# Performance work log

Measured on AMD Instinct MI355X. Metric: run time of the kernel, lower is better.

The kernel has to match this reference:

```python
import jax, jax.numpy as jnp
from jax import lax

D_MODEL = 1024
BATCH = 2
SEQ = 16384
DEPTH = 2
DEC_BATCH = 32
DEC_SEQ = 64
PAST_LEN = 1024

CHUNK = 64
N_MEM = 256
EPS = 1e-6
MLA_HEADS = 8
Q_RANK = 256
KV_RANK = 128
NOPE_DIM = 64
ROPE_DIM = 32
QK_DIM = NOPE_DIM + ROPE_DIM
V_DIM = 64
ROPE_THETA = 10000.0
MLA_SCALE = QK_DIM ** -0.5
Q_BLOCK = 128
ML_HEADS = 4
ML_DH = 128
ML_WIDTH = ML_HEADS * ML_DH
CONV_W = 4
XA_HEADS = 4
XA_DH = D_MODEL // XA_HEADS
XA_SCALE = XA_DH ** -0.5
D_FF = 4 * D_MODEL
OFF_QA = 0
OFF_KVA = OFF_QA + Q_RANK
OFF_KR = OFF_KVA + KV_RANK
OFF_MQK = OFF_KR + ROPE_DIM
OFF_MV = OFF_MQK + 2 * ML_WIDTH
OFF_MI = OFF_MV + ML_WIDTH
OFF_MF = OFF_MI + ML_HEADS
OFF_MO = OFF_MF + ML_HEADS
IN_COLS = OFF_MO + ML_WIDTH


f32 = jnp.float32


def rmsnorm(x, g):
    x32 = x.astype(f32)
    y = x32 * lax.rsqrt(jnp.mean(x32 * x32, axis=-1, keepdims=True) + EPS)
    return (y * g.astype(f32)).astype(x.dtype)


def apply_rope(x, pos):
    half = ROPE_DIM // 2
    inv_freq = ROPE_THETA ** (-jnp.arange(half, dtype=f32) / half)
    ang = pos.astype(f32)[:, None] * inv_freq[None, :]
    ang = ang.reshape(ang.shape[:1] + (1,) * (x.ndim - 3) + (half,))
    cos, sin = jnp.cos(ang), jnp.sin(ang)
    x32 = x.astype(f32)
    x1, x2 = x32[..., :half], x32[..., half:]
    return jnp.concatenate([x1 * cos - x2 * sin, x1 * sin + x2 * cos], axis=-1).astype(x.dtype)


def causal_conv(x, buf, w, b):
    S = x.shape[1]
    xp = jnp.concatenate([buf.astype(x.dtype), x], axis=1)
    y = b + sum(xp[:, j:j + S] * w[j] for j in range(CONV_W))
    return jax.nn.silu(y), xp[:, S:]


def softmax_attend(q, k, v, mask, scale):
    s = jnp.einsum('bqhd,bkhd->bhqk', q.astype(f32), k.astype(f32)) * scale
    if mask is not None:
        s = jnp.where(mask, s, -jnp.inf)
    p = jax.nn.softmax(s, axis=-1)
    return jnp.einsum('bhqk,bkhd->bqhd', p, v.astype(f32)).astype(v.dtype)


def split_projections(p, pos, conv_buf, P):
    B, S, _ = p.shape
    q_lat = rmsnorm(p[..., OFF_QA:OFF_KVA], P['g_qa'])
    q = (q_lat @ P['w_q_up']).reshape(B, S, MLA_HEADS, QK_DIM)
    q = jnp.concatenate([q[..., :NOPE_DIM], apply_rope(q[..., NOPE_DIM:], pos)], axis=-1)
    q = rmsnorm(q, P['g_qnorm'])
    c_kv = rmsnorm(p[..., OFF_KVA:OFF_KR], P['g_kva'])
    k_rope = apply_rope(p[..., OFF_KR:OFF_MQK], pos)
    qk, new_buf = causal_conv(p[..., OFF_MQK:OFF_MV], conv_buf, P['w_conv'], P['b_conv'])
    mq = qk[..., :ML_WIDTH].reshape(B, S, ML_HEADS, ML_DH)
    mk = qk[..., ML_WIDTH:].reshape(B, S, ML_HEADS, ML_DH) * (ML_DH ** -0.5)
    mv = p[..., OFF_MV:OFF_MI].reshape(B, S, ML_HEADS, ML_DH)
    ig = (p[..., OFF_MI:OFF_MF] + P['b_igate']).astype(f32)
    logf = jax.nn.log_sigmoid((p[..., OFF_MF:OFF_MO] + P['b_fgate']).astype(f32))
    og = jax.nn.sigmoid(p[..., OFF_MO:IN_COLS])
    return q, c_kv, k_rope, mq, mk, mv, ig, logf, og, new_buf


def mla_kv(c_kv, k_rope, P):
    B, T, _ = c_kv.shape
    kv = (c_kv @ P['w_kv_up']).reshape(B, T, MLA_HEADS, NOPE_DIM + V_DIM)
    k_r = jnp.broadcast_to(k_rope[:, :, None, :], (B, T, MLA_HEADS, ROPE_DIM))
    k = rmsnorm(jnp.concatenate([kv[..., :NOPE_DIM], k_r], axis=-1), P['g_knorm'])
    return k, kv[..., NOPE_DIM:]


def mla_prompt(q, k, v):
    B, S = q.shape[:2]
    nb = S // Q_BLOCK
    qb = jnp.moveaxis(q.reshape(B, nb, Q_BLOCK, MLA_HEADS, QK_DIM), 1, 0)
    k_chunk = jnp.arange(S) // CHUNK

    def block(args):
        qi, bi = args
        q_chunk = (bi * Q_BLOCK + jnp.arange(Q_BLOCK)) // CHUNK
        mask = k_chunk[None, :] <= q_chunk[:, None]
        return softmax_attend(qi, k, v, mask, MLA_SCALE)

    o = lax.map(block, (qb, jnp.arange(nb)))
    return jnp.moveaxis(o, 0, 1).reshape(B, S, MLA_HEADS * V_DIM)


def mlstm_chunk(state, q, k, v, ig, logf):
    C, n, m = state
    q, k, v = (jnp.swapaxes(a, 1, 2) for a in (q, k, v))
    ig, logf = jnp.swapaxes(ig, 1, 2), jnp.swapaxes(logf, 1, 2)
    L = q.shape[2]
    b = jnp.cumsum(logf, axis=-1)
    causal = jnp.tril(jnp.ones((L, L), dtype=bool))
    d = jnp.where(causal, b[..., :, None] - b[..., None, :] + ig[..., None, :], -jnp.inf)
    inter = b + m[..., None]
    m_t = jnp.maximum(inter, jnp.max(d, axis=-1))
    w = jnp.exp(d - m_t[..., None])
    a_inter = jnp.exp(inter - m_t)
    sqk = jnp.einsum('bhtd,bhsd->bhts', q, k) * w
    num = a_inter[..., None] * jnp.einsum('bhtd,bhde->bhte', q, C) + jnp.einsum('bhts,bhse->bhte', sqk, v)
    qn = a_inter * jnp.einsum('bhtd,bhd->bht', q, n) + jnp.sum(sqk, axis=-1)
    h = num / jnp.maximum(jnp.abs(qn), jnp.exp(-m_t))[..., None]
    b_last = b[..., -1]
    m_end = m_t[..., -1]
    decay = jnp.exp(b_last + m - m_end)
    wk = jnp.exp(b_last[..., None] - b + ig - m_end[..., None])
    C_new = decay[..., None, None] * C + jnp.einsum('bhs,bhsd,bhse->bhde', wk, k, v)
    n_new = decay[..., None] * n + jnp.einsum('bhs,bhsd->bhd', wk, k)
    return jnp.swapaxes(h, 1, 2), (C_new, n_new, m_end)


def mlstm_prompt(mq, mk, mv, ig, logf):
    B, S = mq.shape[:2]
    nc = S // CHUNK

    def to_chunks(a):
        return jnp.moveaxis(a.astype(f32).reshape((B, nc, CHUNK) + a.shape[2:]), 1, 0)

    init = (jnp.zeros((B, ML_HEADS, ML_DH, ML_DH), f32),
            jnp.zeros((B, ML_HEADS, ML_DH), f32),
            jnp.zeros((B, ML_HEADS), f32))

    def step(carry, xs):
        h, carry = mlstm_chunk(carry, *xs)
        return carry, h

    st, h = lax.scan(step, init, tuple(to_chunks(a) for a in (mq, mk, mv, ig, logf)))
    return jnp.moveaxis(h, 0, 1).reshape(B, S, ML_HEADS, ML_DH), st


def mem_kv(mem, P):
    B = mem.shape[0]
    hm = rmsnorm(mem, P['g_mem'])
    k = rmsnorm((hm @ P['w_xk']).reshape(B, N_MEM, XA_HEADS, XA_DH), P['g_xk'])
    v = (hm @ P['w_xv']).reshape(B, N_MEM, XA_HEADS, XA_DH)
    return k, v


def run_layer(x, pos, conv_buf, mlstm_state, past_ckv, past_krope, mem_k, mem_v, P, prompt):
    B, S, _ = x.shape
    p = rmsnorm(x, P['g_mix']) @ P['w_in']
    q, c_kv, k_rope, mq, mk, mv, ig, logf, og, new_buf = split_projections(p, pos, conv_buf, P)
    if prompt:
        k, v = mla_kv(c_kv, k_rope, P)
        a = mla_prompt(q, k, v)
        hm, st = mlstm_prompt(mq, mk, mv, ig, logf)
    else:
        k, v = mla_kv(jnp.concatenate([past_ckv.astype(c_kv.dtype), c_kv], axis=1),
                      jnp.concatenate([past_krope.astype(k_rope.dtype), k_rope], axis=1), P)
        a = softmax_attend(q, k, v, None, MLA_SCALE).reshape(B, S, MLA_HEADS * V_DIM)
        hm, st = mlstm_chunk(tuple(s.astype(f32) for s in mlstm_state),
                             mq.astype(f32), mk.astype(f32), mv.astype(f32), ig, logf)
    hm = rmsnorm(hm.astype(x.dtype), P['g_mhead']).reshape(B, S, ML_WIDTH) * og
    x = x + jnp.concatenate([a, hm], axis=-1) @ P['w_out']
    hx = rmsnorm(x, P['g_xattn'])
    qx = rmsnorm((hx @ P['w_xq']).reshape(B, S, XA_HEADS, XA_DH), P['g_xq'])
    ox = softmax_attend(qx, mem_k, mem_v, None, XA_SCALE).reshape(B, S, D_MODEL)
    x = x + ox @ P['w_xo']
    hf = rmsnorm(x, P['g_mlp'])
    x = x + jnp.square(jax.nn.relu(hf @ P['w_ff1'])) @ P['w_ff2']
    C, n, m = st
    return x, (c_kv, k_rope, C, n, m, new_buf)


def setup_inputs(seed: int = 0) -> dict:
    key = jax.random.key(seed)
    ks = iter(jax.random.split(key, 64))
    L = DEPTH

    def nrm(shape, scale=1.0):
        return jax.random.normal(next(ks), shape, f32) * scale

    def gain(shape):
        return 1.0 + nrm(shape, 0.01)

    return {
        'x_prompt': nrm((BATCH, SEQ, D_MODEL)),
        'x_sample': nrm((DEC_BATCH, DEC_SEQ, D_MODEL)),
        'cache_mla_ckv': nrm((L, DEC_BATCH, PAST_LEN, KV_RANK)),
        'cache_mla_krope': nrm((L, DEC_BATCH, PAST_LEN, ROPE_DIM)),
        'state_mlstm_C': nrm((L, DEC_BATCH, ML_HEADS, ML_DH, ML_DH), 0.05),
        'state_mlstm_n': nrm((L, DEC_BATCH, ML_HEADS, ML_DH), 0.5),
        'state_mlstm_m': nrm((L, DEC_BATCH, ML_HEADS), 0.5),
        'state_mlstm_conv': nrm((L, DEC_BATCH, CONV_W - 1, 2 * ML_WIDTH)),
        'cache_mem_k': nrm((L, DEC_BATCH, N_MEM, XA_HEADS, XA_DH)),
        'cache_mem_v': nrm((L, DEC_BATCH, N_MEM, XA_HEADS, XA_DH)),
        'mem_prompt': nrm((BATCH, N_MEM, D_MODEL)),
        'g_mix': gain((L, D_MODEL)),
        'w_in': nrm((L, D_MODEL, IN_COLS), D_MODEL ** -0.5),
        'g_qa': gain((L, Q_RANK)),
        'w_q_up': nrm((L, Q_RANK, MLA_HEADS * QK_DIM), Q_RANK ** -0.5),
        'g_qnorm': gain((L, QK_DIM)),
        'g_kva': gain((L, KV_RANK)),
        'w_kv_up': nrm((L, KV_RANK, MLA_HEADS * (NOPE_DIM + V_DIM)), KV_RANK ** -0.5),
        'g_knorm': gain((L, QK_DIM)),
        'w_conv': nrm((L, CONV_W, 2 * ML_WIDTH), 0.5),
        'b_conv': nrm((L, 2 * ML_WIDTH), 0.02),
        'b_igate': nrm((L, ML_HEADS), 0.1),
        'b_fgate': jnp.linspace(3.0, 6.0, ML_HEADS, dtype=f32)[None, :] + nrm((L, ML_HEADS), 0.01),
        'g_mhead': gain((L, ML_HEADS, ML_DH)),
        'w_out': nrm((L, D_MODEL, D_MODEL), D_MODEL ** -0.5),
        'g_xattn': gain((L, D_MODEL)),
        'g_mem': gain((L, D_MODEL)),
        'w_xq': nrm((L, D_MODEL, D_MODEL), D_MODEL ** -0.5),
        'w_xk': nrm((L, D_MODEL, D_MODEL), D_MODEL ** -0.5),
        'w_xv': nrm((L, D_MODEL, D_MODEL), D_MODEL ** -0.5),
        'g_xq': gain((L, XA_DH)),
        'g_xk': gain((L, XA_DH)),
        'w_xo': nrm((L, D_MODEL, D_MODEL), D_MODEL ** -0.5),
        'g_mlp': gain((L, D_MODEL)),
        'w_ff1': nrm((L, D_MODEL, D_FF), D_MODEL ** -0.5),
        'w_ff2': nrm((L, D_FF, D_MODEL), D_FF ** -0.5),
    }


def reference(x_prompt, x_sample, cache_mla_ckv, cache_mla_krope, state_mlstm_C, state_mlstm_n,
              state_mlstm_m, state_mlstm_conv, cache_mem_k, cache_mem_v, mem_prompt,
              g_mix, w_in, g_qa, w_q_up, g_qnorm, g_kva, w_kv_up, g_knorm, w_conv, b_conv,
              b_igate, b_fgate, g_mhead, w_out, g_xattn, g_mem, w_xq, w_xk, w_xv, g_xq, g_xk,
# ... rest of the reference not shown
```

## Files before the change

### kernel.hip

```cpp
#include <hip/hip_runtime.h>
#include <hip/hip_cooperative_groups.h>
#include <stdint.h>
#include <stdio.h>
namespace cg = cooperative_groups;

typedef unsigned short u16;
typedef short bf16x8 __attribute__((ext_vector_type(8)));
typedef short s16x4 __attribute__((ext_vector_type(4)));
typedef float f32x16 __attribute__((ext_vector_type(16)));
typedef __bf16 bfv2 __attribute__((ext_vector_type(2)));
typedef float fv2 __attribute__((ext_vector_type(2)));
typedef unsigned u32x4 __attribute__((ext_vector_type(4)));
#define DI __device__ __forceinline__
#define MFMA(a, b, c) __builtin_amdgcn_mfma_f32_32x32x16_bf16((a), (b), (c), 0, 0, 0)

constexpr int NP = 32768;
constexpr int NS = 2048;
constexpr int NTOK = NP + NS;
constexpr int NROWS = NP + 32 * 1088;
constexpr int INC = 2472;
constexpr float EPS = 1e-6f;
constexpr float LOG2E = 1.4426950408889634f;
constexpr int NITEM = 2048 + 128;
constexpr int LDA = 1088;
// ... 157 lines not shown
            const unsigned tg = og / nx;
            if (og + 1u == (tg + 1u) * nx) xb_add(&bar[XB_TOPGEN], 1u);
            else XB_SPIN(xb_ld(&bar[XB_TOPGEN]) == tg, bar);
            __builtin_amdgcn_fence(__ATOMIC_ACQUIRE, "agent");
            xb_add(&bar[XB_XGEN(b.x)], 1u);
            asm volatile("s_waitcnt vmcnt(0)" ::: "memory");
        } else {
            XB_SPIN(xb_ld(&bar[XB_XGEN(b.x)]) == gen, bar);
            __builtin_amdgcn_fence(__ATOMIC_ACQUIRE, "agent");
            asm volatile("s_waitcnt vmcnt(0)" ::: "memory");
        }
    }
    __syncthreads();
}


struct Sched { int xg, xi, ok; };
DI int tidx() { int t = (int)threadIdx.x; asm volatile("" : "+v"(t)); return t; }
DI unsigned pk2(float a, float b) { fv2 v = {a, b}; bfv2 r = __builtin_convertvector(v, bfv2); return __builtin_bit_cast(unsigned, r); }
DI u16 f2bf(float a) { return (u16)(pk2(a, 0.f) & 0xffffu); }
DI float bf2f(u16 v) { return __uint_as_float(((unsigned)v) << 16); }
DI float bflo(unsigned v) { return __uint_as_float(v << 16); }
DI float bfhi(unsigned v) { return __uint_as_float(v & 0xffff0000u); }
DI int crow(int i, int h) { return (i & 3) + 8 * (i >> 2) + 4 * h; }
DI float xhalf_max(float v) {
  unsigned u = __float_as_uint(v);
  auto rr = __builtin_amdgcn_permlane32_swap(u, u, false, false);
  return fmaxf(__uint_as_float(rr[0]), __uint_as_float(rr[1]));
}
DI float xhalf_sum(float v) {
  unsigned u = __float_as_uint(v);
  auto rr = __builtin_amdgcn_permlane32_swap(u, u, false, false);
  return __uint_as_float(rr[0]) + __uint_as_float(rr[1]);
}
DI float wave_sum(float v) {
#pragma unroll
  for (int o = 32; o >= 1; o >>= 1) v += __shfl_xor(v, o);
  return v;
}
DI float wave_max(float v) {
#pragma unroll
  for (int o = 32; o >= 1; o >>= 1) v = fmaxf(v, __shfl_xor(v, o));
  return v;
}
DI void unpack8(uint4 v, float (&x)[8]) {
  x[0] = bflo(v.x); x[1] = bfhi(v.x); x[2] = bflo(v.y); x[3] = bfhi(v.y);
  x[4] = bflo(v.z); x[5] = bfhi(v.z); x[6] = bflo(v.w); x[7] = bfhi(v.w);
}
DI uint4 pack8(const float (&x)[8]) {
  uint4 v; v.x = pk2(x[0], x[1]); v.y = pk2(x[2], x[3]); v.z = pk2(x[4], x[5]); v.w = pk2(x[6], x[7]); return v;
}
DI u16* wsb(const Params& p, size_t off) { return (u16*)(p.ws + off); }
DI float* wsf(const Params& p, size_t off) { return (float*)(p.ws + off); }
DI const float* xrow(const Params& p, int l, int tok) {
  if (l == 0) return tok < NP ? p.x_prompt + (size_t)tok * 1024 : p.x_sample + (size_t)(tok - NP) * 1024;
  return p.out + (size_t)tok * 1024;
}
DI int tok_pos(int tok) { return tok < NP ? (tok & 16383) : 1024 + ((tok - NP) & 63); }

template <int TM, int TN>
DI void gemm_mainloop(const u16* __restrict__ A, long lda, const u16* __restrict__ Bt, long ldb, int K, char* smem,
                      f32x16 (&acc)[TM][TN]) {
  constexpr int BM = 64 * TM, BN = 64 * TN, LD = 72;
  u16* sA = (u16*)smem;
  u16* sB = sA + 2 * BM * LD;
  const int tid = tidx(), lane = tid & 63, w = tid >> 6, r = lane & 31, h = lane >> 5;
  const int wm = w >> 1, wn = w & 1;
  constexpr int NA = BM / 32, NB = BN / 32;
  u32x4 ra[NA], rb[NB];
#pragma unroll
  for (int tm = 0; tm < TM; tm++)
#pragma unroll
    for (int tn = 0; tn < TN; tn++)
#pragma unroll
      for (int i = 0; i < 16; i++) acc[tm][tn][i] = 0.f;
  const int nk = K / 64;
  const int lrow = tid >> 3, lch = (tid & 7) * 8;
  const u16* gA = A + (long)lrow * lda + lch;
  const u16* gB = Bt + (long)lrow * ldb + lch;
  const int soff = lrow * LD + lch;
#define GEMM_GLOAD(k0)                                                                   \
  {                                                                                      \
    _Pragma("unroll") for (int i = 0; i < NA; i++) ra[i] = *(const u32x4*)(gA + (long)(32 * i) * lda + (k0)); \
    _Pragma("unroll") for (int i = 0; i < NB; i++) rb[i] = *(const u32x4*)(gB + (long)(32 * i) * ldb + (k0)); \
  }
#define GEMM_SSTORE(buf)                                                                 \
  {                                                                                      \
    _Pragma("unroll") for (int i = 0; i < NA; i++) *(u32x4*)(sA + (buf) * BM * LD + soff + 32 * i * LD) = ra[i]; \
    _Pragma("unroll") for (int i = 0; i < NB; i++) *(u32x4*)(sB + (buf) * BN * LD + soff + 32 * i * LD) = rb[i]; \
  }
  GEMM_GLOAD(0)
  __syncthreads();
  GEMM_SSTORE(0)
  if (nk > 1) GEMM_GLOAD(64)
  __syncthreads();
  for (int kt = 0; kt < nk; kt++) {
    const int buf = kt & 1;
    const u16* cA = sA + buf * BM * LD + (wm * 32 * TM + r) * LD + h * 8;
    const u16* cB = sB + buf * BN * LD + (wn * 32 * TN + r) * LD + h * 8;
    bf16x8 af[TM], bfr[TN];
#pragma unroll
    for (int tm = 0; tm < TM; tm++) af[tm] = *(const bf16x8*)(cA + tm * 32 * LD);
#pragma unroll
    for (int tn = 0; tn < TN; tn++) bfr[tn] = *(const bf16x8*)(cB + tn * 32 * LD);
    if (kt + 1 < nk) GEMM_SSTORE(buf ^ 1)
    __builtin_amdgcn_sched_barrier(0);
// ... 53 lines not shown
}

struct EpiStoreBf16 {
  static constexpr int PAD = 4;
  u16* out; long ldo; int nmax; float* gates;
  DI void operator()(const float* Ct, int ldc, int m0, int n0, int tid, int bm) const {
#pragma unroll 4
    for (int it = 0; it < bm / 16; it++) {
      int id = tid + 256 * it; int row = id >> 4, c8 = (id & 15) * 8;
      int n = n0 + c8;
      if (n < nmax) {
        const float* c = Ct + row * ldc + c8;
        float4 a = *(const float4*)c, b = *(const float4*)(c + 4);
        uint4 v; v.x = pk2(a.x, a.y); v.y = pk2(a.z, a.w); v.z = pk2(b.x, b.y); v.w = pk2(b.z, b.w);
        *(uint4*)(out + (long)(m0 + row) * ldo + n) = v;
        if (gates != nullptr && n == 1952) {
          float* g = gates + (long)(m0 + row) * 8;
          *(float4*)g = a; *(float4*)(g + 4) = b;
        }
      }
    }
  }
};
struct EpiRelu2 {
  static constexpr int PAD = 4;
  u16* out; long ldo;
  DI void operator()(const float* Ct, int ldc, int m0, int n0, int tid, int bm) const {
#pragma unroll 4
    for (int it = 0; it < bm / 16; it++) {
      int id = tid + 256 * it; int row = id >> 4, c8 = (id & 15) * 8;
      const float* c = Ct + row * ldc + c8;
      float x[8];
#pragma unroll
      for (int j = 0; j < 8; j++) { float v = fmaxf(c[j], 0.f); x[j] = v * v; }
      *(uint4*)(out + (long)(m0 + row) * ldo + n0 + c8) = pack8(x);
    }
  }
};
struct EpiF32 {
  static constexpr int PAD = 4;
  float* out; long ldo;
  DI void operator()(const float* Ct, int ldc, int m0, int n0, int tid, int bm) const {
#pragma unroll 4
    for (int it = 0; it < bm / 16; it++) {
      int id = tid + 256 * it; int row = id >> 4, c8 = (id & 15) * 8;
      const float* c = Ct + row * ldc + c8;
      float* o = out + (long)(m0 + row) * ldo + n0 + c8;
      *(float4*)o = *(const float4*)c; *(float4*)(o + 4) = *(const float4*)(c + 4);
    }
  }
};
struct EpiRes {
  static constexpr int PAD = 4;
  const float* src0; const float* src1; float* dst;
  DI void operator()(const float* Ct, int ldc, int m0, int n0, int tid, int bm) const {
#pragma unroll 4
    for (int it = 0; it < bm / 16; it++) {
      int id = tid + 256 * it; int row = id >> 4, c8 = (id & 15) * 8;
      int m = m0 + row;
      const float* s = (m < NP ? src0 + (size_t)m * 1024 : src1 + (size_t)(m - NP) * 1024) + n0 + c8;
      const float* c = Ct + row * ldc + c8;
      float4 a = *(const float4*)c, b = *(const float4*)(c + 4);
      float4 sa = *(const float4*)s, sb = *(const float4*)(s + 4);
      a.x += sa.x; a.y += sa.y; a.z += sa.z; a.w += sa.w; b.x += sb.x; b.y += sb.y; b.z += sb.z; b.w += sb.w;
      float* o = dst + (size_t)m * 1024 + n0 + c8;
      *(float4*)o = a; *(float4*)(o + 4) = b;
    }
  }
};
struct EpiQ {
  static constexpr int PAD = 1;
  u16* q; const float* rq; const float2* rope; const float* g;
  DI void operator()(const float* Ct, int ldc, int m0, int n0, int tid, int bm) const {
    float* r2s = (float*)((char*)Ct + 60000);
    {
      const int row = tid >> 2, hh = (tid >> 1) & 1, half = tid & 1; const int m = m0 + row;
      const float* c = Ct + row * ldc + hh * 96 + half * 48;
      float ss = 0.f;
#pragma unroll 8
      for (int d = 0; d < 48; d++) ss += c[d] * c[d];
      ss += __shfl_xor(ss, 1);
      const float rqv = rq[m];
      ss *= rqv * rqv;
      if (half == 0) r2s[row * 2 + hh] = rsqrtf(ss * (1.f / 96.f) + EPS) * rqv * (0.10206207261596575f * LOG2E);
    }
    __syncthreads();
#pragma unroll
    for (int it = 0; it < 6; it++) {
      const int id = tid + 256 * it; const int row = id / 24, cc = id % 24; const int hh = cc / 12, c8 = cc % 12;
      const int m = m0 + row;
      const float* c = Ct + row * ldc + hh * 96;
      const float r2 = r2s[row * 2 + hh];
      float x[8];
      if (c8 < 8) {
#pragma unroll
        for (int jj = 0; jj < 8; jj++) x[jj] = c[c8 * 8 + jj] * r2 * g[c8 * 8 + jj];
      } else {
        const int half = c8 & 1;
        const bool second = c8 >= 10;
        const float2* tab = rope + (size_t)tok_pos(m) * 16 + half * 8;
#pragma unroll
        for (int jj = 0; jj < 8; jj++) {
          const int i = half * 8 + jj;
          const float a = c[64 + i], b = c[80 + i]; const float2 cs = tab[jj];
          const float v = second ? (a * cs.y + b * cs.x) : (a * cs.x - b * cs.y);
          x[jj] = v * r2 * g[(second ? 80 : 64) + i];
        }
      }
      *(uint4*)(q + (size_t)m * 768 + n0 + cc * 8) = pack8(x);
    }
  }
};
struct EpiKV {
  static constexpr int PAD = 1;
  u16* Kb; u16* Vt; const float* krope; const float* g;
  DI void operator()(const float* Ct, int ldc, int m0, int n0, int tid, int bm) const {
    const int hd = n0 >> 7;
#pragma unroll
    for (int it = 0; it < 4; it++) {
// ... 296 lines not shown
          pb[qh] = __builtin_bit_cast(bf16x8, pp);
        }
#pragma unroll
        for (int et = 0; et < 2; et++) {
          bf16x8 a = *(const bf16x8*)(cV + et * 32 * LDV + sub * 32 + st * 16);
          o[0][et] = MFMA(a, pb[0], o[0][et]);
          o[1][et] = MFMA(a, pb[1], o[1][et]);
        }
      }
  };
  __syncthreads();
  gload(0);
  sstore(0);
  __syncthreads();
  for (int t = 0; t < ntb; t++) {
    const bool more = (t + 1 < ntb);
    if (more) gload(t + 1);
    __builtin_amdgcn_sched_barrier(0);
    if (t < ntw) { __builtin_amdgcn_s_setprio(1); compute(t & 1); __builtin_amdgcn_s_setprio(0); }
    if (more) sstore((t + 1) & 1);
    __syncthreads();
  }
#pragma unroll
  for (int qh = 0; qh < 2; qh++) {
    const float inv = __builtin_amdgcn_rcpf(xhalf_sum(lrun[qh]));
    u16* Orow = Obase + (long)(qh * 32 + r) * LDA;
#pragma unroll
    for (int et = 0; et < 2; et++)
#pragma unroll
      for (int g = 0; g < 4; g++) {
        uint2 v;
        v.x = pk2(o[qh][et][4 * g + 0] * inv, o[qh][et][4 * g + 1] * inv);
        v.y = pk2(o[qh][et][4 * g + 2] * inv, o[qh][et][4 * g + 3] * inv);
        *(uint2*)(Orow + et * 32 + 8 * g + 4 * h) = v;
      }
  }
}

DI void norm_row_wave(const float* src, u16* dst, int lane) {
  float4 v[4]; float ss = 0.f;
#pragma unroll
  for (int i = 0; i < 4; i++) { v[i] = *(const float4*)(src + i * 256 + lane * 4); ss += v[i].x * v[i].x + v[i].y * v[i].y + v[i].z * v[i].z + v[i].w * v[i].w; }
  ss = wave_sum(ss);
  float rr = rsqrtf(ss * (1.f / 1024.f) + EPS);
#pragma unroll
  for (int i = 0; i < 4; i++) {
    uint2 o; o.x = pk2(v[i].x * rr, v[i].y * rr); o.y = pk2(v[i].z * rr, v[i].w * rr);
    *(uint2*)(dst + i * 256 + lane * 4) = o;
  }
}

DI void phase_norm(const Params& p, int l) {
  const int lane = tidx() & 63, w = tidx() >> 6;
  u16* act = wsb(p, WS_ACT);
  for (int t = blockIdx.x * 4 + w; t < NTOK; t += gridDim.x * 4) norm_row_wave(xrow(p, l, t), act + (size_t)t * LDA, lane);
}

DI void wtile(const float* src, const float* gain, int K, int N, u16* dst, int ldd, int k0, int n0, char* smem) {
  u16* T = (u16*)smem;
  const int tid = tidx();
  __syncthreads();
  {
    const int nn = tid & 63, kk0 = tid >> 6;
    const int n = n0 + nn;
#pragma unroll 4
    for (int i = 0; i < 16; i++) {
      int kk = kk0 + 4 * i;
      float v = 0.f;
      if (n < N) { v = src[(size_t)(k0 + kk) * N + n]; if (gain) v *= gain[k0 + kk]; }
      T[nn * 72 + kk] = f2bf(v);
    }
  }
  __syncthreads();
  {
    const int nn = tid >> 2, kq = tid & 3;
    const uint4* s = (const uint4*)(T + nn * 72 + kq * 16);
    uint4* d = (uint4*)(dst + (size_t)(n0 + nn) * ldd + k0 + kq * 16);
    d[0] = s[0]; d[1] = s[1];
  }
}

DI void phase_prep(const Params& p, char* smem) {
  const int tid = tidx(), lane = tid & 63, w = tid >> 6;
  for (int t = blockIdx.x; t < 2 * 4048; t += gridDim.x) {
    int l = t / 4048, u = t % 4048;
    const float* src; const float* gain = nullptr; int K, N, Npad; size_t doff; int ldd = LDW;
    if (u < 640) { src = p.w_in + (size_t)l * 1024 * INC; gain = p.g_mix + l * 1024; K = 1024; N = INC; Npad = 2560; doff = W_IN; }
    else if (u < 688) { u -= 640; src = p.w_q_up + (size_t)l * 256 * 768; gain = p.g_qa + l * 256; K = 256; N = 768; Npad = 768; doff = W_Q; ldd = LDWQ; }
    else if (u < 720) { u -= 688; src = p.w_kv_up + (size_t)l * 128 * 1024; K = 128; N = 1024; Npad = 1024; doff = W_KV; ldd = LDWKV; }
    else if (u < 976) { u -= 720; src = p.w_out + (size_t)l * 1048576; K = 1024; N = 1024; Npad = 1024; doff = W_OUT; }
    else if (u < 1232) { u -= 976; src = p.w_xq + (size_t)l * 1048576; gain = p.g_xattn + l * 1024; K = 1024; N = 1024; Npad = 1024; doff = W_XQ; }
    else if (u < 1488) { u -= 1232; src = p.w_xk + (size_t)l * 1048576; gain = p.g_mem + l * 1024; K = 1024; N = 1024; Npad = 1024; doff = W_XK; }
    else if (u < 1744) { u -= 1488; src = p.w_xv + (size_t)l * 1048576; gain = p.g_mem + l * 1024; K = 1024; N = 1024; Npad = 1024; doff = W_XV; }
    else if (u < 2000) { u -= 1744; src = p.w_xo + (size_t)l * 1048576; K = 1024; N = 1024; Npad = 1024; doff = W_XO; }
    else if (u < 3024) { u -= 2000; src = p.w_ff1 + (size_t)l * 4194304; gain = p.g_mlp + l * 1024; K = 1024; N = 4096; Npad = 4096; doff = W_FF1; }
    else { u -= 3024; src = p.w_ff2 + (size_t)l * 4194304; K = 4096; N = 1024; Npad = 1024; doff = W_FF2; ldd = LDW2; }
    int nt = Npad / 64;
    int kt = u / nt, ntile = u % nt;
    wtile(src, gain, K, N, wsb(p, WS_W) + (size_t)l * W_LAYER + doff, ldd, kt * 64, ntile * 64, smem);
  }
  float2* tab = (float2*)(p.ws + WS_ROPE);
  for (int t = blockIdx.x; t < 1024; t += gridDim.x) {
    int idx = t * 256 + tid; int pos = idx >> 4, i = idx & 15;
    float inv_freq = __builtin_amdgcn_exp2f(-(float)i * 0.830482023721841f);
    float ang = (float)pos * inv_freq;
    double rev = (double)ang * 0.15915494309189535;
    rev -= rint(rev);
    float fr = (float)rev;
    tab[idx] = make_float2(__builtin_amdgcn_cosf(fr), __builtin_amdgcn_sinf(fr));
  }
  u16* hm = wsb(p, WS_HM);
  for (int t = blockIdx.x * 4 + w; t < 512; t += gridDim.x * 4) norm_row_wave(p.mem_prompt + (size_t)t * 1024, hm + (size_t)t * LDA, lane);
  phase_norm(p, 0);
}

template <class Epi>
DI void phase_gemm128(const Sched& sc, const u16* A, long lda, const u16* Bt, long ldb, int K, int MT, int NT, int SN, char* smem, const Epi& epi);
DI void phase_inproj(const Params& p, const Sched& sc, int l, char* smem) {
  const u16* W = wsb(p, WS_W) + (size_t)l * W_LAYER;
  {
    EpiStoreBf16 epi{wsb(p, WS_BIG + B_P), INC, INC, wsf(p, WS_GATES)};
    phase_gemm128(sc, wsb(p, WS_ACT), LDA, W + W_IN, LDW, 1024, 272, 20, 4, smem, epi);
  }
  if (l == 0) {
    for (int u = blockIdx.x; u < 128; u += gridDim.x) {
      int l2 = u >> 6, which = (u >> 5) & 1, mt = (u >> 3) & 3, nt = u & 7;
      const u16* W2 = wsb(p, WS_W) + (size_t)l2 * W_LAYER + (which ? W_XV : W_XK);
      EpiF32 epi{p.out + (which ? O_PMEMV : O_PMEMK) + (size_t)l2 * 524288, 1024};
      gemm_tile<2, 2>(wsb(p, WS_HM), LDA, W2, LDW, 1024, mt * 128, nt * 128, smem, epi);
    }
  }
}

DI void post_token(const Params& p, int l, int tok, int lane) {
  const u16* pr = wsb(p, WS_BIG + B_P) + (size_t)tok * INC;
  {
    uint2 q4 = *(const uint2*)(pr + lane * 4);
    float a = bflo(q4.x), b = bfhi(q4.x), c = bflo(q4.y), d = bfhi(q4.y);
    float ss = wave_sum(a * a + b * b + c * c + d * d);
    if (lane == 0) wsf(p, WS_RQ)[tok] = rsqrtf(ss * (1.f / 256.f) + EPS);
  }
  const bool prompt = tok < NP;
  int b, s, row, pos; float* ckv_out; float* kr_out;
  if (prompt) {
    b = tok >> 14; s = tok & 16383; row = tok; pos = s;
    ckv_out = p.out + O_PCKV + ((size_t)(l * 2 + b) * 16384 + s) * 128;
    kr_out = p.out + O_PKROPE + ((size_t)(l * 2 + b) * 16384 + s) * 32;
  } else {
    int t2 = tok - NP; b = t2 >> 6; s = t2 & 63; row = NP + b * 1088 + 1024 + s; pos = 1024 + s;
    ckv_out = p.out + O_SCKV + ((size_t)(l * 32 + b) * 64 + s) * 128;
    kr_out = p.out + O_SKROPE + ((size_t)(l * 32 + b) * 64 + s) * 32;
  }
  {
    unsigned c2 = *(const unsigned*)(pr + 256 + lane * 2);
    float c0 = bflo(c2), c1 = bfhi(c2);
    float ss = wave_sum(c0 * c0 + c1 * c1);
    float rr = rsqrtf(ss * (1.f / 128.f) + EPS);
    float o0 = c0 * rr * p.g_kva[l * 128 + lane * 2], o1 = c1 * rr * p.g_kva[l * 128 + lane * 2 + 1];
    *(float2*)(ckv_out + lane * 2) = make_float2(o0, o1);
    *(unsigned*)(wsb(p, WS_CKV) + (size_t)row * 128 + lane * 2) = pk2(o0, o1);
  }
  if (lane < 16) {
    float x1 = bf2f(pr[384 + lane]), x2 = bf2f(pr[400 + lane]);
    float2 cs = ((const float2*)(p.ws + WS_ROPE))[(size_t)pos * 16 + lane];
    float o1 = x1 * cs.x - x2 * cs.y, o2 = x1 * cs.y + x2 * cs.x;
    kr_out[lane] = o1; kr_out[16 + lane] = o2;
    float* ka = wsf(p, WS_KROPE) + (size_t)row * 32;
    ka[lane] = o1; ka[16 + lane] = o2;
  }
  const int S = prompt ? 16384 : 64;
  if (s >= S - 3) {
    int j = s - (S - 3);
    float* dst = prompt ? p.out + O_PCONV + ((size_t)(l * 2 + b) * 3 + j) * 1024 : p.out + O_SCONV + ((size_t)(l * 32 + b) * 3 + j) * 1024;
#pragma unroll 4
    for (int i = 0; i < 16; i++) dst[lane + 64 * i] = bf2f(pr[416 + lane + 64 * i]);
// ... 304 lines not shown
#pragma unroll 8
    for (int s = 0; s < 64; s++) rs += bf2f(pr[s]);
    const u16* qr = sQ + tid * 136;
#pragma unroll 8
    for (int d = 0; d < 128; d++) qd += bf2f(qr[d]) * sn[d];
    float qn = sa[tid] * qd + rs;
    sinv[tid] = __builtin_amdgcn_rcpf(fmaxf(fabsf(qn), sden[tid]));
  }
  const int tq = w & 1, eb = (w >> 1) * 2;
  f32x16 a1[2], a2[2];
#pragma unroll
  for (int et = 0; et < 2; et++)
#pragma unroll
    for (int i = 0; i < 16; i++) { a1[et][i] = 0.f; a2[et][i] = 0.f; }
  const u16* slot = wsb(p, WS_BIG + B_ST) + (size_t)item * 16384;
#pragma unroll
  for (int ks = 0; ks < 8; ks++) {
    bf16x8 a = *(const bf16x8*)(sQ + (tq * 32 + r) * 136 + ks * 16 + h * 8);
#pragma unroll
    for (int et = 0; et < 2; et++) {
      bf16x8 b = *(const bf16x8*)(slot + ((eb + et) * 32 + r) * 128 + ks * 16 + h * 8);
      a1[et] = MFMA(a, b, a1[et]);
    }
  }
#pragma unroll
  for (int ks = 0; ks < 4; ks++) {
    bf16x8 a = *(const bf16x8*)(sP + (tq * 32 + r) * 72 + ks * 16 + h * 8);
#pragma unroll
    for (int et = 0; et < 2; et++) {
      bf16x8 b = *(const bf16x8*)(sVt + ((eb + et) * 32 + r) * 72 + ks * 16 + h * 8);
      a2[et] = MFMA(a, b, a2[et]);
    }
  }
  __syncthreads();
#pragma unroll
  for (int et = 0; et < 2; et++)
#pragma unroll
    for (int i = 0; i < 16; i++) {
      int t = tq * 32 + crow(i, h);
      sH[t * 132 + (eb + et) * 32 + r] = (sa[t] * a1[et][i] + a2[et][i]) * sinv[t];
    }
  __syncthreads();
  {
    const int t = tid >> 2, part = tid & 3;
    const float* hr = sH + t * 132 + part * 32;
    float ss = 0.f;
#pragma unroll 8
    for (int j = 0; j < 32; j++) ss += hr[j] * hr[j];
    ss += __shfl_xor(ss, 1); ss += __shfl_xor(ss, 2);
    const float rr = rsqrtf(ss * (1.f / 128.f) + EPS);
    const int tok = ci.tok0 + t;
    const u16* og = wsb(p, WS_BIG + B_P) + (size_t)tok * INC + 1960 + ci.h * 128 + part * 32;
    const float* gm = p.g_mhead + (size_t)l * 512 + ci.h * 128 + part * 32;
    u16* o = wsb(p, WS_ACT) + (size_t)tok * LDA + 512 + ci.h * 128 + part * 32;
#pragma unroll
    for (int c8 = 0; c8 < 4; c8++) {
      float gv[8], x[8];
      unpack8(*(const uint4*)(og + c8 * 8), gv);
#pragma unroll
      for (int j = 0; j < 8; j++) x[j] = hr[c8 * 8 + j] * rr * gm[c8 * 8 + j] * __builtin_amdgcn_rcpf(1.f + __expf(-gv[j]));
      *(uint4*)(o + c8 * 8) = pack8(x);
    }
  }
}

DI void xkv_item(const Params& p, int l, int item, char* smem) {
  const int tid = tidx();
  const int kg = item & 3, hh = (item >> 2) & 3, bidx = item >> 4;
  u16* T = (u16*)smem;
  __syncthreads();
  const int key = tid >> 2, qt = tid & 3;
  const int mem = kg * 64 + key;
  const bool prompt = bidx < 2;
  float* kp; const float* vp;
  if (prompt) {
    kp = p.out + O_PMEMK + (((size_t)(l * 2 + bidx) * 256 + mem) * 4 + hh) * 256 + qt * 64;
    vp = p.out + O_PMEMV + (((size_t)(l * 2 + bidx) * 256 + mem) * 4 + hh) * 256 + qt * 64;
  } else {
    kp = (float*)(p.cache_mem_k + (((size_t)(l * 32 + bidx - 2) * 256 + mem) * 4 + hh) * 256 + qt * 64);
    vp = p.cache_mem_v + (((size_t)(l * 32 + bidx - 2) * 256 + mem) * 4 + hh) * 256 + qt * 64;
  }
  float rr = 1.f;
  if (prompt) {
    float ss = 0.f;
#pragma unroll 4
    for (int j = 0; j < 16; j++) { float4 v = *(const float4*)(kp + j * 4); ss += v.x * v.x + v.y * v.y + v.z * v.z + v.w * v.w; }
    ss += __shfl_xor(ss, 1); ss += __shfl_xor(ss, 2);
    rr = rsqrtf(ss * (1.f / 256.f) + EPS);
  }
  const float* gk = p.g_xk + l * 256 + qt * 64;
  const float* gq = p.g_xq + l * 256 + qt * 64;
  u16* xk = wsb(p, WS_BIG + B_XK) + ((size_t)(bidx * 4 + hh) * 256 + mem) * 256 + qt * 64;
#pragma unroll 2
  for (int c8 = 0; c8 < 8; c8++) {
    float4 a = *(const float4*)(kp + c8 * 8), b = *(const float4*)(kp + c8 * 8 + 4);
    float x[8] = {a.x, a.y, a.z, a.w, b.x, b.y, b.z, b.w};
    if (prompt) {
#pragma unroll
      for (int j = 0; j < 8; j++) x[j] = x[j] * rr * gk[c8 * 8 + j];
      *(float4*)(kp + c8 * 8) = make_float4(x[0], x[1], x[2], x[3]);
      *(float4*)(kp + c8 * 8 + 4) = make_float4(x[4], x[5], x[6], x[7]);
    }
#pragma unroll
    for (int j = 0; j < 8; j++) x[j] = x[j] * gq[c8 * 8 + j] * (0.0625f * LOG2E);
    *(uint4*)(xk + c8 * 8) = pack8(x);
    float4 va = *(const float4*)(vp + c8 * 8), vb = *(const float4*)(vp + c8 * 8 + 4);
    float y[8] = {va.x, va.y, va.z, va.w, vb.x, vb.y, vb.z, vb.w};
// ... 11 lines not shown
      v.y = (unsigned)T[(kb + 2) * 264 + e] | ((unsigned)T[(kb + 3) * 264 + e] << 16);
      v.z = (unsigned)T[(kb + 8) * 264 + e] | ((unsigned)T[(kb + 9) * 264 + e] << 16);
      v.w = (unsigned)T[(kb + 10) * 264 + e] | ((unsigned)T[(kb + 11) * 264 + e] << 16);
      *(uint4*)(xv + oct * 8) = v;
    }
  }
}

DI void phase_C2(const Params& p, int l, char* smem) {
  for (int t = blockIdx.x; t < 544; t += gridDim.x) xkv_item(p, l, t, smem);
}
DI void phase_C1(const Params& p, int l, char* smem) {
  const int lane = tidx() & 63, w = tidx() >> 6;
  for (int t = blockIdx.x; t < NITEM; t += gridDim.x) mlstm_m1(p, l, t, smem);
  for (int t = blockIdx.x * 4 + w; t < NTOK + 32768; t += gridDim.x * 4) {
    if (t < NTOK) post_token(p, l, t, lane); else post_past(p, l, t - NTOK, lane);
  }
}

DI void phase_D(const Params& p, int l, char* smem) {
  const int n_scan = 256 + 4096;
  const int n_q = 544 * 4;
  const u16* W = wsb(p, WS_W) + (size_t)l * W_LAYER;
  for (int t = blockIdx.x; t < n_scan + n_q; t += gridDim.x) {
    if (t < n_scan) mlstm_m2(p, l, t, smem);
    else {
      int u = t - n_scan; int mt = u >> 2, nt = u & 3;
      EpiQ epi{wsb(p, WS_BIG + B_Q), wsf(p, WS_RQ), (const float2*)(p.ws + WS_ROPE), p.g_qnorm + l * 96};
      gemm_tile<1, 3>(wsb(p, WS_BIG + B_P), INC, W + W_Q, LDWQ, 256, mt * 64, nt * 192, smem, epi);
    }
  }
}

DI void phase_E(const Params& p, int l, char* smem) {
  for (int t = blockIdx.x; t < NITEM; t += gridDim.x) mlstm_m3(p, l, t, smem);
}

DI void phase_F(const Params& p, int l, char* smem) {
  const u16* W = wsb(p, WS_W) + (size_t)l * W_LAYER;
  for (int t = blockIdx.x; t < 528 * 8; t += gridDim.x) {
    int mt = t >> 3, nt = t & 7;
    EpiKV epi{wsb(p, WS_BIG + B_K), wsb(p, WS_BIG + B_VT), wsf(p, WS_KROPE), p.g_knorm + l * 96};
    gemm_tile<2, 2>(wsb(p, WS_CKV), 128, W + W_KV, LDWKV, 128, mt * 128, nt * 128, smem, epi);
  }
}

DI void phase_G(const Params& p, const Sched& sc, char* smem) {
  const int G = gridDim.x, j = blockIdx.x;
  const int lane = tidx() & 63, w = tidx() >> 6, r = lane & 31;
  const int NIT = 2048 + 256;
  const u16* qb = wsb(p, WS_BIG + B_Q);
  const u16* Kb = wsb(p, WS_BIG + B_K);
  const u16* Vt = wsb(p, WS_BIG + B_VT);
  u16* act = wsb(p, WS_ACT);
  auto run_prompt = [&](int bh, int bi) {
    int b = bh >> 3, hd = bh & 7;
    int tok = b * 16384 + bi * 128 + w * 32 + r;
    flash_item<96, 2, 64, true, false, true, true>(qb + (size_t)tok * 768 + hd * 96, true, 2 * bi + 2, 2 * bi + 1 + (w >> 1),
                                             Kb + ((size_t)hd * NROWS + b * 16384) * 96, 96, Vt + (size_t)hd * 64 * LDVT + b * 16384, LDVT, 0,
                                             act + (size_t)tok * LDA + hd * 64, smem);
  };
  auto run_sample = [&](int u) {
    int b = u >> 3, hd = u & 7;
    int tok = NP + b * 64 + (w & 1) * 32 + r;
    size_t row0 = (size_t)NP + b * 1088;
    flash_item<96, 2, 64, true, false, true, true>(qb + (size_t)tok * 768 + hd * 96, w < 2, 17, 17, Kb + ((size_t)hd * NROWS + row0) * 96, 96,
                                             Vt + (size_t)hd * 64 * LDVT + row0, LDVT, 0, act + (size_t)tok * LDA + hd * 64, smem);
  };
  if (sc.ok) {
    const int xg = sc.xg, xi = sc.xi;
    for (int pass = 0; pass < 2; pass++) {
      const int bh = xg + 8 * pass, b = bh >> 3, hd = bh & 7;
      const int bi = pass ? 63 - xi : xi;
      const int tok0 = b * 16384 + bi * 256 + w * 64;
      flash_item64(qb + (size_t)tok0 * 768 + hd * 96, 4 * bi + 4, 4 * bi + w + 1, Kb + ((size_t)hd * NROWS + b * 16384) * 96,
                   Vt + (size_t)hd * 64 * LDVT + b * 16384, act + (size_t)tok0 * LDA + hd * 64, smem);
    }
    if ((j & 1) == 0) run_sample(j >> 1);
  } else {
    for (int k = 0; k * G < NIT; k++) {
      int it = (k & 1) ? (k * G + (G - 1 - j)) : (k * G + j);
      if (it >= NIT) continue;
      if (it < 2048) run_prompt(it & 15, 127 - (it >> 4)); else run_sample(it - 2048);
    }
  }
}

DI void xattn_item(const u16* Qtile  , const u16* Kbase, const u16* Vtbase, u16* Otile, char* smem) {
  constexpr int LDQ = 264, LDV = 40;
  u16* sQ = (u16*)smem;
  u16* sK = sQ + 64 * LDQ;
  u16* sV = sK + 32 * LDQ;
  const int tid = tidx(), lane = tid & 63, w = tid >> 6, r = lane & 31, h = lane >> 5;
  const int qrow = 32 * (w & 1) + r, e0 = 128 * (w >> 1);
  u32x4 rk[4], rv[4];
  auto gload = [&](int t) {
#pragma unroll
    for (int i = 0; i < 4; i++) {
      int id = tid + 256 * i;
      rk[i] = *(const u32x4*)(Kbase + (long)(t * 32 + (id >> 5)) * 256 + (id & 31) * 8);
      rv[i] = *(const u32x4*)(Vtbase + (long)(id >> 2) * LDXV + t * 32 + (id & 3) * 8);
    }
  };
  auto sstore = [&]() {
#pragma unroll
    for (int i = 0; i < 4; i++) {
      int id = tid + 256 * i;
// ... 51 lines not shown
      if (__any(mx > 8.f)) {
        const float d = fmaxf(mx, 0.f);
        const float alpha = __builtin_amdgcn_exp2f(-d);
        mrun += d;
        lrun *= alpha;
#pragma unroll
        for (int et = 0; et < 4; et++)
#pragma unroll
          for (int i = 0; i < 16; i++) o[et][i] *= alpha;
#pragma unroll
        for (int i = 0; i < 16; i++) s[i] -= d;
      }
      float psum = 0.f;
#pragma unroll
      for (int i = 0; i < 16; i++) { float pv = __builtin_amdgcn_exp2f(s[i]); s[i] = pv; psum += pv; }
      lrun += psum;
#pragma unroll
      for (int st = 0; st < 2; st++) {
        uint4 pp;
        pp.x = pk2(s[8 * st + 0], s[8 * st + 1]); pp.y = pk2(s[8 * st + 2], s[8 * st + 3]);
        pp.z = pk2(s[8 * st + 4], s[8 * st + 5]); pp.w = pk2(s[8 * st + 6], s[8 * st + 7]);
        bf16x8 pb = __builtin_bit_cast(bf16x8, pp);
#pragma unroll
        for (int et = 0; et < 4; et++) {
          bf16x8 a = *(const bf16x8*)(sV + (e0 + et * 32 + r) * LDV + st * 16 + 8 * h);
          o[et] = MFMA(a, pb, o[et]);
        }
      }
    }
    __builtin_amdgcn_s_setprio(0);
    __builtin_amdgcn_sched_barrier(0);
    __syncthreads();
    if (t + 1 < 8) { sstore(); __syncthreads(); }
  }
  {
    float lt = xhalf_sum(lrun);
    float inv = __builtin_amdgcn_rcpf(lt);
    u16* Orow = Otile + (long)qrow * LDA + e0;
#pragma unroll
    for (int et = 0; et < 4; et++)
#pragma unroll
      for (int g = 0; g < 4; g++) {
        uint2 v;
        v.x = pk2(o[et][4 * g + 0] * inv, o[et][4 * g + 1] * inv);
        v.y = pk2(o[et][4 * g + 2] * inv, o[et][4 * g + 3] * inv);
        *(uint2*)(Orow + et * 32 + 8 * g + 4 * h) = v;
      }
  }
}

DI void phase_K(const Params& p, char* smem) {
  const int lane = tidx() & 63, w = tidx() >> 6, r = lane & 31;
  const u16* qx = wsb(p, WS_BIG + B_QX);
  u16* act = wsb(p, WS_ACT);
  for (int t = blockIdx.x; t < 2176; t += gridDim.x) {
    int bidx, hh, tok0;
    if (t < 2048) { bidx = t >> 10; hh = (t >> 8) & 3; tok0 = bidx * 16384 + (t & 255) * 64; }
    else { int u = t - 2048; bidx = 2 + (u >> 2); hh = u & 3; tok0 = NP + (u >> 2) * 64; }
    const u16* Kb = wsb(p, WS_BIG + B_XK) + (size_t)(bidx * 4 + hh) * 65536;
    const u16* Vt = wsb(p, WS_BIG + B_XVT) + (size_t)(bidx * 4 + hh) * 256 * LDXV;
    xattn_item(qx + (size_t)tok0 * LDA + hh * 256, Kb, Vt, act + (size_t)tok0 * LDA + hh * 256, smem);
  }
  (void)lane; (void)w; (void)r;
}

template <class Epi>
DI void phase_gemm128(const Sched& sc, const u16* A, long lda, const u16* Bt, long ldb, int K, int MT, int NT, int SN, char* smem, const Epi& epi) {
  if (sc.ok) {
    const int xg = sc.xg, xi = sc.xi;
    const int SM = 64 / SN;
    const int sng = NT / SN, smg = MT / SM;
    const int nst = smg * sng;
    const int left = nst & 7;
    const int nfull = (left > 0 && left <= 4) ? nst - left : nst;
    for (int st = xg; st < nfull; st += 8) {
      int sm = st / sng, sn = st % sng;
      int mt = sm * SM + xi / SN, nt = sn * SN + xi % SN;
      gemm_tile<2, 2>(A, lda, Bt, ldb, K, mt * 128, nt * 128, smem, epi);
    }
    if (nfull < nst) {
      const int q = xg * 64 + xi;
      if (q < left * 128) {
        const int tile = q >> 1, half = q & 1;
        const int st = nfull + (tile >> 6), t64 = tile & 63;
        int sm = st / sng, sn = st % sng;
        int mt = sm * SM + t64 / SN, nt = sn * SN + t64 % SN;
        gemm_tile<1, 2>(A, lda, Bt, ldb, K, mt * 128 + half * 64, nt * 128, smem, epi);
      }
    }
  } else {
    for (int t = blockIdx.x; t < MT * NT; t += gridDim.x) {
      int mt = t / NT, nt = t % NT;
      gemm_tile<2, 2>(A, lda, Bt, ldb, K, mt * 128, nt * 128, smem, epi);
    }
  }
}

#if defined(__HIP_DEVICE_COMPILE__)
typedef const __attribute__((address_space(4))) Params* KargPtr;
#define KARG_LOAD KargPtr pp4 = (KargPtr)__builtin_amdgcn_kernarg_segment_ptr(); asm volatile("" : "+s"(pp4)); const Params p = *pp4;
#else
#define KARG_LOAD const Params p{};
#endif
template <int L>
DI void run_layer(const Sched& sc, int ph_begin, int ph_end, char* smem, const XcdBarrier& xb) {
  const int base = 1 + 15 * L;
#define RUN_PHASE(S, ...)  RUN_PHASE_R(S, 1, __VA_ARGS__)
#define RUN_PHASE_R(S, R, ...)                                    \
  {                                                          \
    const int ph = base + (S);                               \
    if (ph >= ph_begin && ph < ph_end) {                     \
      for (int rep_ = 0; rep_ < (R); rep_++) {               \
        KARG_LOAD                                            \
        const u16* W = wsb(p, WS_W) + (size_t)L * W_LAYER;   \
        const float* xs0 = (L == 0) ? p.x_prompt : p.out;    \
        const float* xs1 = (L == 0) ? p.x_sample : p.out + (size_t)NP * 1024; \
        (void)W; (void)xs0; (void)xs1;                       \
        __VA_ARGS__;                                         \
        if (ph + 1 < ph_end) xcd_barrier(xb);                \
      }                                                      \
    }                                                        \
  }
  if (L > 0) RUN_PHASE(0, phase_norm(p, L))
  RUN_PHASE_R(1, REP_INPROJ, phase_inproj(p, sc, L, smem))
  RUN_PHASE_R(2, REP_C, { phase_C1(p, L, smem); phase_C2(p, L, smem); })
  RUN_PHASE(3, phase_D(p, L, smem))
  RUN_PHASE_R(4, REP_E, phase_E(p, L, smem))
  RUN_PHASE_R(5, REP_F, phase_F(p, L, smem))
  RUN_PHASE_R(6, REP_G, phase_G(p, sc, smem))
  RUN_PHASE(7, { EpiRes epi{xs0, xs1, p.out}; phase_gemm128(sc, wsb(p, WS_ACT), LDA, W + W_OUT, LDW, 1024, 272, 8, 8, smem, epi); })
  RUN_PHASE_R(8, REP_NORM, phase_norm(p, 1))
  RUN_PHASE(9, { EpiStoreBf16 epi{wsb(p, WS_BIG + B_QX), LDA, 1024, nullptr}; phase_gemm128(sc, wsb(p, WS_ACT), LDA, W + W_XQ, LDW, 1024, 272, 8, 8, smem, epi); })
  RUN_PHASE_R(10, REP_K, phase_K(p, smem))
  RUN_PHASE(11, { EpiRes epi{p.out, p.out + (size_t)NP * 1024, p.out}; phase_gemm128(sc, wsb(p, WS_ACT), LDA, W + W_XO, LDW, 1024, 272, 8, 8, smem, epi); })
  RUN_PHASE(12, phase_norm(p, 1))
  RUN_PHASE_R(13, REP_FF1, { EpiRelu2 epi{wsb(p, WS_BIG + B_H1), LDH1}; phase_gemm128(sc, wsb(p, WS_ACT), LDA, W + W_FF1, LDW, 1024, 272, 32, 8, smem, epi); })
  RUN_PHASE(14, { EpiRes epi{p.out, p.out + (size_t)NP * 1024, p.out}; phase_gemm128(sc, wsb(p, WS_BIG + B_H1), LDH1, W + W_FF2, LDW2, 4096, 272, 8, 8, smem, epi); })
#undef RUN_PHASE
#undef RUN_PHASE_R
}

__global__ void __launch_bounds__(256, 2) fwd_megakernel(Params p, int ph_begin, int ph_end) {
  __shared__ __attribute__((aligned(16))) char smem[SMEM_BYTES];
  cg::grid_group grid = cg::this_grid();
  __shared__ int s_rank;
  __shared__ __attribute__((aligned(16))) unsigned xb_words[4];
  if (tidx() < 4) xb_words[tidx()] = 0u;
  __syncthreads();
  const XcdBarrier xb = xcd_barrier_post((unsigned*)(p.ws + WS_BAR), (volatile LAS unsigned*)&xb_words);
  Sched sc;
  sc.xg = (int)((unsigned)__builtin_amdgcn_s_getreg((3 << 11) | 20) & 7u);
  unsigned* cnt = (unsigned*)(p.ws + WS_CNT);
  if (tidx() == 0) s_rank = (int)atomicAdd(&cnt[sc.xg], 1u);
  __syncthreads();
  sc.xi = __builtin_amdgcn_readfirstlane(s_rank);
  sc.ok = 0;
  if (ph_begin <= 0 && 0 < ph_end) {
    phase_prep(p, smem);
    if (ph_end < 0) grid.sync();
    if (1 < ph_end) xcd_barrier(xb);
  }
  {
    int ok = (gridDim.x == 512);
#pragma unroll
    for (int i = 0; i < 8; i++) ok &= (__atomic_load_n(&cnt[i], __ATOMIC_RELAXED) == 64u);
    sc.ok = ok;
  }
  run_layer<0>(sc, ph_begin, ph_end, smem, xb);
  run_layer<1>(sc, ph_begin, ph_end, smem, xb);
}

extern "C" void kernel_launch(void* const* d_in, const int* in_sizes, int n_in, void* d_out, int out_size, void* d_ws, size_t ws_size,
                              hipStream_t stream) {
  static int grid_blocks = 0;
  if (!grid_blocks) {
    int dev = 0, cus = 0, per_cu = 0;
    (void)hipGetDevice(&dev);
    (void)hipDeviceGetAttribute(&cus, hipDeviceAttributeMultiprocessorCount, dev);
    (void)hipOccupancyMaxActiveBlocksPerMultiprocessor(&per_cu, fwd_megakernel, 256, 0);
    per_cu = 2;
    grid_blocks = cus * per_cu;
  }
  Params p{};
  const float** pp = (const float**)&p;
  for (int i = 0; i < 36; i++) pp[i] = (const float*)d_in[i];
  p.out = (float*)d_out;
  p.ws = (char*)d_ws;
  int ph_begin = 0, ph_end = 31;
  (void)hipMemsetAsync((char*)d_ws + WS_CNT, 0, 256 + 16384, stream);
  void* args[] = {&p, &ph_begin, &ph_end};
// ... 4 lines not shown
```

Measured before the change: 6.327 ms.

## Keep the residual stream in bf16 workspace and move normalized activations into the output buffer

The residual stream between sub-layers is now stored as bf16 (stride LDA) in the workspace instead of fp32 in the output buffer. The normalized activation buffer moves into the output buffer's memory. The residual epilogues read and write bf16, and only the last layer's FF2 epilogue writes the fp32 output. This roughly halves the bytes moved by the residual-add and RMSNorm phases. In exchange, each residual add is rounded to bf16, which adds error that accumulates across the six sub-layer additions.

```diff
diff --git a/kernel.hip b/kernel.hip
--- a/kernel.hip
+++ b/kernel.hip
@@ -233,6 +233,8 @@
 }
 DI u16* wsb(const Params& p, size_t off) { return (u16*)(p.ws + off); }
 DI float* wsf(const Params& p, size_t off) { return (float*)(p.ws + off); }
+DI u16* actp(const Params& p) { return (u16*)p.out; }
+DI u16* xres(const Params& p) { return (u16*)(p.ws + WS_ACT); }
 DI const float* xrow(const Params& p, int l, int tok) {
   if (l == 0) return tok < NP ? p.x_prompt + (size_t)tok * 1024 : p.x_sample + (size_t)(tok - NP) * 1024;
   return p.out + (size_t)tok * 1024;
@@ -392,19 +394,30 @@
 };
 struct EpiRes {
   static constexpr int PAD = 4;
-  const float* src0; const float* src1; float* dst;
+  const float* src0; const float* src1;
+  const u16* srcb; u16* dstb; float* dstf;
   DI void operator()(const float* Ct, int ldc, int m0, int n0, int tid, int bm) const {
 #pragma unroll 4
     for (int it = 0; it < bm / 16; it++) {
       int id = tid + 256 * it; int row = id >> 4, c8 = (id & 15) * 8;
       int m = m0 + row;
-      const float* s = (m < NP ? src0 + (size_t)m * 1024 : src1 + (size_t)(m - NP) * 1024) + n0 + c8;
       const float* c = Ct + row * ldc + c8;
       float4 a = *(const float4*)c, b = *(const float4*)(c + 4);
-      float4 sa = *(const float4*)s, sb = *(const float4*)(s + 4);
-      a.x += sa.x; a.y += sa.y; a.z += sa.z; a.w += sa.w; b.x += sb.x; b.y += sb.y; b.z += sb.z; b.w += sb.w;
-      float* o = dst + (size_t)m * 1024 + n0 + c8;
-      *(float4*)o = a; *(float4*)(o + 4) = b;
+      float x[8];
+      if (srcb != nullptr) {
+        unpack8(*(const uint4*)(srcb + (size_t)m * LDA + n0 + c8), x);
+      } else {
+        const float* sp = (m < NP ? src0 + (size_t)m * 1024 : src1 + (size_t)(m - NP) * 1024) + n0 + c8;
+        float4 sa = *(const float4*)sp, sb = *(const float4*)(sp + 4);
+        x[0] = sa.x; x[1] = sa.y; x[2] = sa.z; x[3] = sa.w; x[4] = sb.x; x[5] = sb.y; x[6] = sb.z; x[7] = sb.w;
+      }
+      x[0] += a.x; x[1] += a.y; x[2] += a.z; x[3] += a.w; x[4] += b.x; x[5] += b.y; x[6] += b.z; x[7] += b.w;
+      if (dstf != nullptr) {
+        float* o = dstf + (size_t)m * 1024 + n0 + c8;
+        *(float4*)o = make_float4(x[0], x[1], x[2], x[3]); *(float4*)(o + 4) = make_float4(x[4], x[5], x[6], x[7]);
+      } else {
+        *(uint4*)(dstb + (size_t)m * LDA + n0 + c8) = pack8(x);
+      }
     }
   }
 };
@@ -807,8 +820,29 @@
 
 DI void phase_norm(const Params& p, int l) {
   const int lane = tidx() & 63, w = tidx() >> 6;
-  u16* act = wsb(p, WS_ACT);
-  for (int t = blockIdx.x * 4 + w; t < NTOK; t += gridDim.x * 4) norm_row_wave(xrow(p, l, t), act + (size_t)t * LDA, lane);
+  u16* act = actp(p);
+  if (l == 0) {
+    for (int t = blockIdx.x * 4 + w; t < NTOK; t += gridDim.x * 4) norm_row_wave(xrow(p, 0, t), act + (size_t)t * LDA, lane);
+  } else {
+    const u16* xr = xres(p);
+    for (int t = blockIdx.x * 4 + w; t < NTOK; t += gridDim.x * 4) {
+      const u16* src = xr + (size_t)t * LDA + lane * 16;
+      float x[16];
+      { float a[8], b[8]; unpack8(*(const uint4*)src, a); unpack8(*(const uint4*)(src + 8), b);
+#pragma unroll
+        for (int j = 0; j < 8; j++) { x[j] = a[j]; x[8 + j] = b[j]; } }
+      float ss = 0.f;
+#pragma unroll
+      for (int j = 0; j < 16; j++) ss += x[j] * x[j];
+      ss = wave_sum(ss);
+      const float rr = rsqrtf(ss * (1.f / 1024.f) + EPS);
+      float y0[8], y1[8];
+#pragma unroll
+      for (int j = 0; j < 8; j++) { y0[j] = x[j] * rr; y1[j] = x[8 + j] * rr; }
+      u16* dst = act + (size_t)t * LDA + lane * 16;
+      *(uint4*)dst = pack8(y0); *(uint4*)(dst + 8) = pack8(y1);
+    }
+  }
 }
 
 DI void wtile(const float* src, const float* gain, int K, int N, u16* dst, int ldd, int k0, int n0, char* smem) {
@@ -875,7 +909,7 @@
   const u16* W = wsb(p, WS_W) + (size_t)l * W_LAYER;
   {
     EpiStoreBf16 epi{wsb(p, WS_BIG + B_P), INC, INC, wsf(p, WS_GATES)};
-    phase_gemm128(sc, wsb(p, WS_ACT), LDA, W + W_IN, LDW, 1024, 272, 20, 4, smem, epi);
+    phase_gemm128(sc, actp(p), LDA, W + W_IN, LDW, 1024, 272, 20, 4, smem, epi);
   }
   if (l == 0) {
     for (int u = blockIdx.x; u < 128; u += gridDim.x) {
@@ -1286,7 +1320,7 @@
     const int tok = ci.tok0 + t;
     const u16* og = wsb(p, WS_BIG + B_P) + (size_t)tok * INC + 1960 + ci.h * 128 + part * 32;
     const float* gm = p.g_mhead + (size_t)l * 512 + ci.h * 128 + part * 32;
-    u16* o = wsb(p, WS_ACT) + (size_t)tok * LDA + 512 + ci.h * 128 + part * 32;
+    u16* o = actp(p) + (size_t)tok * LDA + 512 + ci.h * 128 + part * 32;
 #pragma unroll
     for (int c8 = 0; c8 < 4; c8++) {
       float gv[8], x[8];
@@ -1404,7 +1438,7 @@
   const u16* qb = wsb(p, WS_BIG + B_Q);
   const u16* Kb = wsb(p, WS_BIG + B_K);
   const u16* Vt = wsb(p, WS_BIG + B_VT);
-  u16* act = wsb(p, WS_ACT);
+  u16* act = actp(p);
   auto run_prompt = [&](int bh, int bi) {
     int b = bh >> 3, hd = bh & 7;
     int tok = b * 16384 + bi * 128 + w * 32 + r;
@@ -1562,7 +1596,7 @@
 DI void phase_K(const Params& p, char* smem) {
   const int lane = tidx() & 63, w = tidx() >> 6, r = lane & 31;
   const u16* qx = wsb(p, WS_BIG + B_QX);
-  u16* act = wsb(p, WS_ACT);
+  u16* act = actp(p);
   for (int t = blockIdx.x; t < 2176; t += gridDim.x) {
     int bidx, hh, tok0;
     if (t < 2048) { bidx = t >> 10; hh = (t >> 8) & 3; tok0 = bidx * 16384 + (t & 255) * 64; }
@@ -1638,14 +1672,14 @@
   RUN_PHASE_R(4, REP_E, phase_E(p, L, smem))
   RUN_PHASE_R(5, REP_F, phase_F(p, L, smem))
   RUN_PHASE_R(6, REP_G, phase_G(p, sc, smem))
-  RUN_PHASE(7, { EpiRes epi{xs0, xs1, p.out}; phase_gemm128(sc, wsb(p, WS_ACT), LDA, W + W_OUT, LDW, 1024, 272, 8, 8, smem, epi); })
+  RUN_PHASE(7, { EpiRes epi{xs0, xs1, (L == 0) ? (const u16*)nullptr : (const u16*)xres(p), xres(p), nullptr}; phase_gemm128(sc, actp(p), LDA, W + W_OUT, LDW, 1024, 272, 8, 8, smem, epi); })
   RUN_PHASE_R(8, REP_NORM, phase_norm(p, 1))
-  RUN_PHASE(9, { EpiStoreBf16 epi{wsb(p, WS_BIG + B_QX), LDA, 1024, nullptr}; phase_gemm128(sc, wsb(p, WS_ACT), LDA, W + W_XQ, LDW, 1024, 272, 8, 8, smem, epi); })
+  RUN_PHASE(9, { EpiStoreBf16 epi{wsb(p, WS_BIG + B_QX), LDA, 1024, nullptr}; phase_gemm128(sc, actp(p), LDA, W + W_XQ, LDW, 1024, 272, 8, 8, smem, epi); })
   RUN_PHASE_R(10, REP_K, phase_K(p, smem))
-  RUN_PHASE(11, { EpiRes epi{p.out, p.out + (size_t)NP * 1024, p.out}; phase_gemm128(sc, wsb(p, WS_ACT), LDA, W + W_XO, LDW, 1024, 272, 8, 8, smem, epi); })
+  RUN_PHASE(11, { EpiRes epi{nullptr, nullptr, xres(p), xres(p), nullptr}; phase_gemm128(sc, actp(p), LDA, W + W_XO, LDW, 1024, 272, 8, 8, smem, epi); })
   RUN_PHASE(12, phase_norm(p, 1))
-  RUN_PHASE_R(13, REP_FF1, { EpiRelu2 epi{wsb(p, WS_BIG + B_H1), LDH1}; phase_gemm128(sc, wsb(p, WS_ACT), LDA, W + W_FF1, LDW, 1024, 272, 32, 8, smem, epi); })
-  RUN_PHASE(14, { EpiRes epi{p.out, p.out + (size_t)NP * 1024, p.out}; phase_gemm128(sc, wsb(p, WS_BIG + B_H1), LDH1, W + W_FF2, LDW2, 4096, 272, 8, 8, smem, epi); })
+  RUN_PHASE_R(13, REP_FF1, { EpiRelu2 epi{wsb(p, WS_BIG + B_H1), LDH1}; phase_gemm128(sc, actp(p), LDA, W + W_FF1, LDW, 1024, 272, 32, 8, smem, epi); })
+  RUN_PHASE(14, { EpiRes epi{nullptr, nullptr, xres(p), xres(p), (L == 1) ? p.out : (float*)nullptr}; phase_gemm128(sc, wsb(p, WS_BIG + B_H1), LDH1, W + W_FF2, LDW2, 4096, 272, 8, 8, smem, epi); })
 #undef RUN_PHASE
 #undef RUN_PHASE_R
 }
```

Result: faster. 6.189 ms (-2.2%).
